# Kernel tuning notes

Hardware: AMD Instinct MI355X
Metric: run time of the kernel (lower is better)

## Reference

```python
"""Two-layer interleaved hybrid decoder trunk (causal).

Layer i uses token mixer (i mod 2): 0 -> chunked causal gMLP spatial gating,
1 -> sliding-window (128) grouped-query attention with learned per-head sinks
and partial rotary. Each layer is a macaron block:
  x += 1/2 * SwiGLU(RMSNorm(x))
  x += TokenMixer(RMSNorm(x))
  x += 1/2 * SwiGLU(RMSNorm(x))
  x += sigmoid(RMSNorm(x) @ W_gate) * (p[i] @ W_proj)      (per-layer embedding)
followed at the end by one final RMSNorm.

Inputs: x (BATCH, SEQ, D_MODEL) float32, p (DEPTH, BATCH, SEQ, 256) float32,
plus all weights. Output: (BATCH, SEQ, D_MODEL).
"""
import jax, jax.numpy as jnp
from jax import lax

D_MODEL = 2048
BATCH = 4
SEQ = 4096
DEPTH = 2

N_MIXERS = 2
N_GMLP_LAYERS = (DEPTH + 1) // 2
N_SWA_LAYERS = DEPTH // 2
D_FF = 5632
FFN_RESIDUAL_WEIGHT = 0.5
PLE_DIM = 256
RMS_EPS = 1e-6
LN_EPS = 1e-5
CHUNK = 128
GMLP_WIDTH = 2 * D_MODEL
GMLP_GROUPS = 16
GMLP_GROUP_DIM = GMLP_WIDTH // GMLP_GROUPS
N_Q_HEADS = 32
N_KV_HEADS = 4
HEAD_DIM = 64
Q_PER_KV = N_Q_HEADS // N_KV_HEADS
WINDOW = 128
ROPE_THETA = 500000.0
ROPE_DIM = HEAD_DIM // 4


def rms_norm(x, g):
    xf = x.astype(jnp.float32)
    y = xf * lax.rsqrt(jnp.mean(xf * xf, axis=-1, keepdims=True) + RMS_EPS)
    return (y * g.astype(jnp.float32)).astype(x.dtype)


def layer_norm(x, g, b):
    xf = x.astype(jnp.float32)
    mu = jnp.mean(xf, axis=-1, keepdims=True)
    var = jnp.mean(jnp.square(xf - mu), axis=-1, keepdims=True)
    y = (xf - mu) * lax.rsqrt(var + LN_EPS)
    return (y * g.astype(jnp.float32) + b.astype(jnp.float32)).astype(x.dtype)


def swiglu(h, w1, w3, w2):
    return (jax.nn.silu(h @ w1) * (h @ w3)) @ w2


def gmlp_chunk_mixer(h, w_in, ln_g, ln_b, w_s, b_s, w_out):
    """Causal chunked spatial gating: out = W_out (u * (W_s v + b)).
    w_s: (G, CHUNK, CHUNK) per channel group, lower-triangular incl. diagonal."""
    B, S, _ = h.shape
    z = jax.nn.gelu(h @ w_in, approximate=False)
    u, v = jnp.split(z, 2, axis=-1)
    v = layer_norm(v, ln_g, ln_b)
    v = v.reshape(B, S // CHUNK, CHUNK, GMLP_GROUPS, GMLP_GROUP_DIM)
    causal = jnp.tril(jnp.ones((CHUNK, CHUNK), dtype=bool))
    w = jnp.where(causal[None], w_s, jnp.zeros((), w_s.dtype))
    s = jnp.einsum('gts,bcsgd->bctgd', w, v) + b_s.T[:, :, None]
    gated = u * s.reshape(B, S, GMLP_WIDTH)
    return gated @ w_out


def rope_tables(S):
    inv_freq = ROPE_THETA ** (-jnp.arange(0, ROPE_DIM, 2, dtype=jnp.float32) / ROPE_DIM)
    ang = jnp.arange(S, dtype=jnp.float32)[:, None] * inv_freq[None, :]
    return jnp.cos(ang), jnp.sin(ang)


def apply_partial_rope(x, cos, sin):
    """x: (B,S,H,HEAD_DIM); rotate first ROPE_DIM dims (half-split pairs)."""
    half = ROPE_DIM // 2
    c = cos[:, None, :].astype(x.dtype)
    s = sin[:, None, :].astype(x.dtype)
    x1 = x[..., :half]
    x2 = x[..., half:ROPE_DIM]
    return jnp.concatenate([x1 * c - x2 * s, x2 * c + x1 * s, x[..., ROPE_DIM:]], axis=-1)


def swa_sink_attention(h, wq, bq, wk, bk, wv, bv, sinks, wo, bo):
    """Causal sliding-window GQA (window WINDOW incl. self) with per-head sink logits,
    evaluated on banded blocks: each 128-query block sees its own and the previous key block."""
    B, S, _ = h.shape
    NB = S // WINDOW
    q = (h @ wq + bq).reshape(B, S, N_Q_HEADS, HEAD_DIM)
    k = (h @ wk + bk).reshape(B, S, N_KV_HEADS, HEAD_DIM)
    v = (h @ wv + bv).reshape(B, S, N_KV_HEADS, HEAD_DIM)
    cos, sin = rope_tables(S)
    q = apply_partial_rope(q, cos, sin)
    k = apply_partial_rope(k, cos, sin)
    q = q.reshape(B, NB, WINDOW, N_KV_HEADS, Q_PER_KV, HEAD_DIM)
    k = k.reshape(B, NB, WINDOW, N_KV_HEADS, HEAD_DIM)
    v = v.reshape(B, NB, WINDOW, N_KV_HEADS, HEAD_DIM)
    pad = ((0, 0), (1, 0), (0, 0), (0, 0), (0, 0))
    kb = jnp.concatenate([jnp.pad(k, pad)[:, :-1], k], axis=2)
    vb = jnp.concatenate([jnp.pad(v, pad)[:, :-1], v], axis=2)
    scores = jnp.einsum('bnqkgd,bnskd->bnkgqs', q, kb).astype(jnp.float32) * (HEAD_DIM ** -0.5)
    qpos = jnp.arange(WINDOW)[:, None] + WINDOW
    kpos = jnp.arange(2 * WINDOW)[None, :]
    diff = qpos - kpos
    band = (diff >= 0) & (diff < WINDOW)
    has_prev = (jnp.arange(NB) > 0)[:, None, None]
    valid = jnp.where(has_prev, band[None], (band & (kpos >= WINDOW))[None])
    scores = jnp.where(valid[None, :, None, None], scores, -jnp.inf)
    sink = sinks.astype(jnp.float32).reshape(N_KV_HEADS, Q_PER_KV)[None, None, :, :, None, None]
    m = jnp.maximum(jnp.max(scores, axis=-1, keepdims=True), sink)
    e = jnp.exp(scores - m)
    denom = jnp.sum(e, axis=-1, keepdims=True) + jnp.exp(sink - m)
    probs = (e / denom).astype(vb.dtype)
    o = jnp.einsum('bnkgqs,bnskd->bnqkgd', probs, vb).reshape(B, S, N_Q_HEADS * HEAD_DIM)
    return o @ wo + bo


def per_layer_embedding(x, p_i, g, w_gate, w_proj):
    gate = jax.nn.sigmoid(rms_norm(x, g) @ w_gate)
    return gate * (p_i @ w_proj)


def setup_inputs(seed: int = 0) -> dict:
    key = jax.random.key(seed)
    ks = iter(jax.random.split(key, 40))
    f32 = jnp.float32

    def dense(shape, scale=1.0):
        return jax.random.normal(next(ks), shape, f32) * (scale * shape[-2] ** -0.5)

    def gain(shape):
        return 1.0 + 0.02 * jax.random.normal(next(ks), shape, f32)

    def bias(shape, s=0.02):
        return s * jax.random.normal(next(ks), shape, f32)

    out_scale = (2.0 * DEPTH) ** -0.5
    NA, NBL = N_GMLP_LAYERS, N_SWA_LAYERS
    QW = N_Q_HEADS * HEAD_DIM
    KW = N_KV_HEADS * HEAD_DIM
    return {
        "x": jax.random.normal(next(ks), (BATCH, SEQ, D_MODEL), f32),
        "p": jax.random.normal(next(ks), (DEPTH, BATCH, SEQ, PLE_DIM), f32),
        "ffn1_norm": gain((DEPTH, D_MODEL)),
        "ffn1_w1": dense((DEPTH, D_MODEL, D_FF)),
        "ffn1_w3": dense((DEPTH, D_MODEL, D_FF)),
        "ffn1_w2": dense((DEPTH, D_FF, D_MODEL), out_scale),
        "mix_norm": gain((DEPTH, D_MODEL)),
        "ffn2_norm": gain((DEPTH, D_MODEL)),
        "ffn2_w1": dense((DEPTH, D_MODEL, D_FF)),
        "ffn2_w3": dense((DEPTH, D_MODEL, D_FF)),
        "ffn2_w2": dense((DEPTH, D_FF, D_MODEL), out_scale),
        "ple_norm": gain((DEPTH, D_MODEL)),
        "ple_w_gate": dense((DEPTH, D_MODEL, D_MODEL)),
        "ple_w_proj": dense((DEPTH, PLE_DIM, D_MODEL), out_scale),
        "gmlp_w_in": dense((NA, D_MODEL, 2 * GMLP_WIDTH)),
        "gmlp_ln_g": gain((NA, GMLP_WIDTH)),
        "gmlp_ln_b": bias((NA, GMLP_WIDTH)),
        "gmlp_w_s": dense((NA, GMLP_GROUPS, CHUNK, CHUNK), 0.5),
        "gmlp_b_s": 1.0 + bias((NA, GMLP_GROUPS, CHUNK)),
        "gmlp_w_out": dense((NA, GMLP_WIDTH, D_MODEL), out_scale),
        "swa_wq": dense((NBL, D_MODEL, QW)),
        "swa_bq": bias((NBL, QW)),
        "swa_wk": dense((NBL, D_MODEL, KW)),
        "swa_bk": bias((NBL, KW)),
        "swa_wv": dense((NBL, D_MODEL, KW)),
        "swa_bv": bias((NBL, KW)),
        "swa_sinks": 0.5 * jax.random.normal(next(ks), (NBL, N_Q_HEADS), f32),
        "swa_wo": dense((NBL, QW, D_MODEL), out_scale),
        "swa_bo": bias((NBL, D_MODEL)),
        "final_norm": gain((D_MODEL,)),
    }


def reference(x, p, ffn1_norm, ffn1_w1, ffn1_w3, ffn1_w2, mix_norm,
              ffn2_norm, ffn2_w1, ffn2_w3, ffn2_w2,
              ple_norm, ple_w_gate, ple_w_proj,
              gmlp_w_in, gmlp_ln_g, gmlp_ln_b, gmlp_w_s, gmlp_b_s, gmlp_w_out,
              swa_wq, swa_bq, swa_wk, swa_bk, swa_wv, swa_bv, swa_sinks, swa_wo, swa_bo,
              final_norm):
    for i in range(DEPTH):
        x = x + FFN_RESIDUAL_WEIGHT * swiglu(rms_norm(x, ffn1_norm[i]), ffn1_w1[i], ffn1_w3[i], ffn1_w2[i])
        h = rms_norm(x, mix_norm[i])
        j = i // N_MIXERS
        if i % N_MIXERS == 0:
            x = x + gmlp_chunk_mixer(h, gmlp_w_in[j], gmlp_ln_g[j], gmlp_ln_b[j],
                                     gmlp_w_s[j], gmlp_b_s[j], gmlp_w_out[j])
        else:
            x = x + swa_sink_attention(h, swa_wq[j], swa_bq[j], swa_wk[j], swa_bk[j],
                                       swa_wv[j], swa_bv[j], swa_sinks[j], swa_wo[j], swa_bo[j])
        x = x + FFN_RESIDUAL_WEIGHT * swiglu(rms_norm(x, ffn2_norm[i]), ffn2_w1[i], ffn2_w3[i], ffn2_w2[i])
        x = x + per_layer_embedding(x, p[i], ple_norm[i], ple_w_gate[i], ple_w_proj[i])
    return rms_norm(x, final_norm)
```

## Files before the change

kernel.hip:

```cpp
#include <hip/hip_runtime.h>
#include <cstdio>
#include <cstdint>
#include <cmath>
namespace pg8 {
#define PG8_LAS __attribute__((address_space(3)))
typedef unsigned short bf16_t;
typedef short bf16x8 __attribute__((ext_vector_type(8)));
typedef float f32x4 __attribute__((ext_vector_type(4)));
typedef unsigned u32x4 __attribute__((ext_vector_type(4)));
constexpr int BM = 256, BK = 64, HALF = 128, HTB = HALF * BK * 2  , STAGE_BYTES = 8 * HTB, NXCD = 8, WGM = 8;

__host__ __device__ __forceinline__ int lds_byte(int r, int c) { const int st = (r >> 4) * 2 + (c >> 5), rr = r & 15, cc = c & 31, ob = rr * 64 + cc * 2; return st * 1024 + (ob ^ (((ob >> 9) & 1) << 5)); }
__host__ __device__ __forceinline__ void stage_rc(int b, int& R, int& C) { const int st = b / 1024, sb = b % 1024, swz = sb ^ (((sb >> 9) & 1) << 5); R = (st >> 1) * 16 + swz / 64; C = (st & 1) * 32 + (swz % 64) / 2; }
__host__ __device__ __forceinline__ int perm32(int rho) { const int n = rho >> 4, i = rho & 15; return 8 * (i >> 2) + 4 * n + (i & 3); }

struct Unit { int pm, pn; };
struct Gemm { const bf16_t* A; const bf16_t* Bt; int M, N, K, lda; size_t a_tstep; int a_blk, a_sh; };

struct StaticOrder {
    int nM, nN, nwg, G, c;
    __host__ __device__ void init(int M, int N, int G_, int c_) { nM = M / BM; nN = N / BM; nwg = nM * nN; G = G_; c = c_; }
    __host__ __device__ bool next(int i, Unit& u) const {
        const long L = (long)i * G + c; if (L >= nwg) return false;
        int wgid = (int)L; { const int q = nwg / NXCD, r = nwg % NXCD, xcd = wgid % NXCD, off = wgid / NXCD; wgid = (xcd < r ? xcd * (q + 1) : r * (q + 1) + (xcd - r) * q) + off; }
        const int nig = WGM * nN, gid = wgid / nig, fm = gid * WGM, gsz = (nM - fm) < WGM ? (nM - fm) : WGM;
        u.pm = fm + ((wgid % nig) % gsz); u.pn = (wgid % nig) / gsz; return true;
    }
    __device__ __forceinline__ void a_ready(const Unit&) const {}
    __device__ __forceinline__ void done(const Unit&) const {}
};

__device__ __forceinline__ unsigned cvt_pk_bf16(float lo, float hi) { unsigned r; asm volatile("v_cvt_pk_bf16_f32 %0, %1, %2" : "=v"(r) : "v"(lo), "v"(hi)); return r; }
typedef float f32x2 __attribute__((ext_vector_type(2)));
__device__ __forceinline__ f32x2 gelu_pk(f32x2 v) {
    const f32x2 av = __builtin_elementwise_abs(v), d = av * 0.2316418882f + 1.0f;
    f32x2 t; t.x = __builtin_amdgcn_rcpf(d.x); t.y = __builtin_amdgcn_rcpf(d.y);
    f32x2 q = t * 0.5307027145f + (-0.7265760135f); q = q * t + 0.7107068705f; q = q * t + (-0.142248368f); q = q * t + 0.127414796f; q = q * t;
    const f32x2 s = (v * v) * (-0.72134752044f);
    f32x2 e; e.x = __builtin_amdgcn_exp2f(s.x); e.y = __builtin_amdgcn_exp2f(s.y);
    const f32x2 m = v * (q * e), r = v - m;
    f32x2 o; o.x = v.x < 0.f ? m.x : r.x; o.y = v.y < 0.f ? m.y : r.y; return o;
}
constexpr int XD = 2048;
typedef unsigned u32x2 __attribute__((ext_vector_type(2)));
__device__ __forceinline__ float row_rstd(const float* ssqp, int row, int fq) {
    const f32x4* p = (const f32x4*)(ssqp + (size_t)row * 32 + fq * 8);
    const f32x4 a = p[0], b = p[1];
    float s = ((a[0] + a[1]) + (a[2] + a[3])) + ((b[0] + b[1]) + (b[2] + b[3]));
    s += __shfl_xor(s, 16); s += __shfl_xor(s, 32);
    return __builtin_amdgcn_rsqf(s * (1.0f / 2048.0f) + 1e-6f);
}
__device__ __forceinline__ float tile_rstd(const PG8_LAS float* rsl, const float* ssqp, int row, int fq) { return rsl ? rsl[row & (BM - 1)] : row_rstd(ssqp, row, fq); }
__device__ __forceinline__ float sigmoid_f(float z) { return __builtin_amdgcn_rcpf(1.0f + __builtin_amdgcn_exp2f(z * -1.4426950408889634f)); }
__device__ __forceinline__ u32x4 pack8(const f32x4& v0, const f32x4& v1) { u32x4 w; w.x = cvt_pk_bf16(v0[0], v0[1]); w.y = cvt_pk_bf16(v0[2], v0[3]); w.z = cvt_pk_bf16(v1[0], v1[1]); w.w = cvt_pk_bf16(v1[2], v1[3]); return w; }
__device__ __forceinline__ float bf_lo(unsigned w) { return __uint_as_float(w << 16); }
__device__ __forceinline__ float bf_hi(unsigned w) { return __uint_as_float(w & 0xffff0000u); }

struct EpiSwiGLU {
    static constexpr bool PERM = true, AFTER_DRAIN = false;
    bf16_t* H; size_t pstride; const float* ssqp; const PG8_LAS float* rsl;
    __device__ __forceinline__ void operator()(const f32x4 (&acc)[2][2][4][2], const Unit& u, int wr, int wc, int fr, int fq) const {
        const int row0 = u.pm * BM + wr * 64 + fr, col0 = u.pn * HALF + wc * 32 + 8 * fq;
        float rs[2][4];
#pragma unroll
        for (int ai = 0; ai < 2; ++ai) {
#pragma unroll
            for (int m = 0; m < 4; ++m) rs[ai][m] = tile_rstd(rsl, ssqp, row0 + ai * HALF + m * 16, fq);
            asm volatile("" ::: "memory"); }
        asm volatile("" ::: "memory");
#pragma unroll
        for (int ai = 0; ai < 2; ++ai)
#pragma unroll
            for (int m = 0; m < 4; ++m) { const int row = row0 + ai * HALF + m * 16; const float r = rs[ai][m];
                f32x4 h[2];
#pragma unroll
                for (int n = 0; n < 2; ++n) { const f32x4 a = acc[ai][0][m][n] * r, b = acc[ai][1][m][n] * r;
#pragma unroll
                    for (int e = 0; e < 4; ++e) h[n][e] = a[e] * b[e] * sigmoid_f(a[e]); }
                *(u32x4*)(H + (size_t)u.pm * pstride + (size_t)u.pn * 32768 + (size_t)(wr * 64 + fr + ai * HALF + m * 16) * HALF + wc * 32 + 8 * fq) = pack8(h[0], h[1]); }
    }
};
__device__ __forceinline__ void unpack8(const u32x4& w, f32x4& v0, f32x4& v1) { v0 = (f32x4){bf_lo(w.x), bf_hi(w.x), bf_lo(w.y), bf_hi(w.y)}; v1 = (f32x4){bf_lo(w.z), bf_hi(w.z), bf_lo(w.w), bf_hi(w.w)}; }
template <bool F32IN> struct EpiResid {
    static constexpr bool PERM = true, AFTER_DRAIN = false;
    static constexpr int NB = F32IN ? 2 : 4;
    const float* xin_f; const bf16_t* xin_b; bf16_t* xb; float* ssq_out; const float* bias; float alpha;
    __device__ __forceinline__ void operator()(const f32x4 (&acc)[2][2][4][2], const Unit& u, int wr, int wc, int fr, int fq) const {
        const int row0 = u.pm * BM + wr * 64 + fr, col0 = u.pn * BM + wc * 32 + 8 * fq;
        const size_t tb = (size_t)(u.pm * 8 + u.pn) * 65536 + wc * 32 + 8 * fq; const int rit0 = wr * 64 + fr;
        f32x4 bv[2][2];
#pragma unroll
        for (int bj = 0; bj < 2; ++bj)
#pragma unroll
            for (int n = 0; n < 2; ++n) bv[bj][n] = bias ? *(const f32x4*)(bias + col0 + bj * HALF + 4 * n) : (f32x4){0.f, 0.f, 0.f, 0.f};
#pragma unroll
        for (int ai = 0; ai < 2; ++ai)
#pragma unroll
          for (int mh = 0; mh < 4 / NB; ++mh) {
            f32x4 xv[NB][2][2]; u32x4 xw[NB][2];
#pragma unroll
            for (int mm = 0; mm < NB; ++mm)
#pragma unroll
                for (int bj = 0; bj < 2; ++bj) { const size_t off = (size_t)(row0 + ai * HALF + (NB * mh + mm) * 16) * XD + col0 + bj * HALF;
                    if constexpr (F32IN) { xv[mm][bj][0] = *(const f32x4*)(xin_f + off); xv[mm][bj][1] = *(const f32x4*)(xin_f + off + 4); }
                    else xw[mm][bj] = *(const u32x4*)(xin_b + tb + (size_t)(rit0 + ai * HALF + (NB * mh + mm) * 16) * BM + bj * HALF); }
            asm volatile("" ::: "memory");
#pragma unroll
            for (int mm = 0; mm < NB; ++mm) { const int m = NB * mh + mm; const int row = row0 + ai * HALF + m * 16; const size_t off = (size_t)row * XD + col0; float ss = 0.f;
#pragma unroll
                for (int bj = 0; bj < 2; ++bj) {
                    f32x4 x0, x1; if constexpr (F32IN) { x0 = xv[mm][bj][0]; x1 = xv[mm][bj][1]; } else unpack8(xw[mm][bj], x0, x1);
                    const f32x4 v0 = x0 + acc[ai][bj][m][0] * alpha + bv[bj][0], v1 = x1 + acc[ai][bj][m][1] * alpha + bv[bj][1];
                    *(u32x4*)(xb + tb + (size_t)(rit0 + ai * HALF + m * 16) * BM + bj * HALF) = pack8(v0, v1);
                    ss += (v0[0] * v0[0] + v0[1] * v0[1]) + (v0[2] * v0[2] + v0[3] * v0[3]) + (v1[0] * v1[0] + v1[1] * v1[1]) + (v1[2] * v1[2] + v1[3] * v1[3]); }
                ss += __shfl_xor(ss, 16); ss += __shfl_xor(ss, 32);
                if (fq == 0) ssq_out[(size_t)row * 32 + u.pn * 4 + wc] = ss; }
            asm volatile("" ::: "memory");
          }
    }
};
struct EpiGelu {
    static constexpr bool PERM = true, AFTER_DRAIN = false;
    bf16_t* Z; int ldz; const float* ssqp; float* vstat; const PG8_LAS float* rsl;
    __device__ __forceinline__ void operator()(const f32x4 (&acc)[2][2][4][2], const Unit& u, int wr, int wc, int fr, int fq) const {
        const int row0 = u.pm * BM + wr * 64 + fr, col0 = u.pn * BM + wc * 32 + 8 * fq;
        float rsv[2][4];
#pragma unroll
        for (int ai = 0; ai < 2; ++ai) {
#pragma unroll
            for (int m = 0; m < 4; ++m) rsv[ai][m] = tile_rstd(rsl, ssqp, row0 + ai * HALF + m * 16, fq);
            asm volatile("" ::: "memory"); }
        asm volatile("" ::: "memory");
#pragma unroll
        for (int ai = 0; ai < 2; ++ai)
#pragma unroll
            for (int m = 0; m < 4; ++m) { const int row = row0 + ai * HALF + m * 16; const float rs = rsv[ai][m]; float s1 = 0.f, s2 = 0.f;
#pragma unroll
                for (int bj = 0; bj < 2; ++bj) { f32x4 v0 = acc[ai][bj][m][0] * rs, v1 = acc[ai][bj][m][1] * rs;
                    const f32x2 a = gelu_pk((f32x2){v0[0], v0[1]}), b = gelu_pk((f32x2){v0[2], v0[3]}), c = gelu_pk((f32x2){v1[0], v1[1]}), d = gelu_pk((f32x2){v1[2], v1[3]});
                    v0 = (f32x4){a.x, a.y, b.x, b.y}; v1 = (f32x4){c.x, c.y, d.x, d.y};
                    *(u32x4*)(Z + (size_t)u.pm * 2097152 + (size_t)u.pn * 65536 + (size_t)(wr * 64 + fr + ai * HALF + m * 16) * BM + wc * 32 + 8 * fq + bj * HALF) = pack8(v0, v1);
                    s1 += ((v0[0] + v0[1]) + (v0[2] + v0[3])) + ((v1[0] + v1[1]) + (v1[2] + v1[3]));
                    s2 += (v0[0] * v0[0] + v0[1] * v0[1]) + (v0[2] * v0[2] + v0[3] * v0[3]) + (v1[0] * v1[0] + v1[1] * v1[1]) + (v1[2] * v1[2] + v1[3] * v1[3]); }
                if (u.pn >= 16) { s1 += __shfl_xor(s1, 16); s1 += __shfl_xor(s1, 32); s2 += __shfl_xor(s2, 16); s2 += __shfl_xor(s2, 32);
                    if (fq == 0) *(f32x2*)(vstat + ((size_t)row * 64 + (u.pn - 16) * 4 + wc) * 2) = (f32x2){s1, s2}; } }
    }
};
struct EpiQKV {
    static constexpr bool PERM = true, AFTER_DRAIN = false;
    bf16_t* O; int ldo; const float* ssqp; const float* bq; const float* bk; const float* bv; const PG8_LAS float* rsl;
    __device__ __forceinline__ void operator()(const f32x4 (&acc)[2][2][4][2], const Unit& u, int wr, int wc, int fr, int fq) const {
        const int row0 = u.pm * BM + wr * 64 + fr, cin = wc * 32 + 8 * fq, col0 = u.pn * BM + cin;
        const float* bp = bq ? (u.pn < 8 ? bq + u.pn * BM : (u.pn == 8 ? bk : bv)) + cin : nullptr;
        f32x4 bvv[2][2];
#pragma unroll
        for (int bj = 0; bj < 2; ++bj)
#pragma unroll
            for (int n = 0; n < 2; ++n) bvv[bj][n] = bp ? *(const f32x4*)(bp + bj * HALF + 4 * n) : (f32x4){0.f, 0.f, 0.f, 0.f};
#pragma unroll
        for (int ai = 0; ai < 2; ++ai) {
            float rsv[4];
#pragma unroll
            for (int m = 0; m < 4; ++m) rsv[m] = ssqp ? tile_rstd(rsl, ssqp, row0 + ai * HALF + m * 16, fq) : 1.0f;
            asm volatile("" ::: "memory");
#pragma unroll
            for (int m = 0; m < 4; ++m) { const int row = row0 + ai * HALF + m * 16; const float rs = rsv[m];
#pragma unroll
                for (int bj = 0; bj < 2; ++bj) *(u32x4*)(O + (size_t)row * ldo + col0 + bj * HALF) = pack8(acc[ai][bj][m][0] * rs + bvv[bj][0], acc[ai][bj][m][1] * rs + bvv[bj][1]); }
            asm volatile("" ::: "memory");
        }
    }
};
template <bool LAST> struct EpiPLE {
    static constexpr bool PERM = true, AFTER_DRAIN = false;
    const bf16_t* xin_b; float* xout_f; bf16_t* xb; float* ssq_out; const float* ssqp; const bf16_t* pj; const PG8_LAS float* rsl;
    __device__ __forceinline__ void operator()(const f32x4 (&acc)[2][2][4][2], const Unit& u, int wr, int wc, int fr, int fq) const {
        const int row0 = u.pm * BM + wr * 64 + fr, col0 = u.pn * BM + wc * 32 + 8 * fq;
        const size_t tb = (size_t)(u.pm * 8 + u.pn) * 65536 + wc * 32 + 8 * fq; const int rit0 = wr * 64 + fr;
#pragma unroll
        for (int ai = 0; ai < 2; ++ai)
#pragma unroll
            for (int mh = 0; mh < 2; ++mh) {
                float rsv[2];
#pragma unroll
                for (int mm = 0; mm < 2; ++mm) rsv[mm] = tile_rstd(rsl, ssqp, row0 + ai * HALF + (2 * mh + mm) * 16, fq);
                u32x4 xw[2][2], pv[2][2];
#pragma unroll
                for (int mm = 0; mm < 2; ++mm)
#pragma unroll
                    for (int bj = 0; bj < 2; ++bj) { const size_t off = (size_t)(row0 + ai * HALF + (2 * mh + mm) * 16) * XD + col0 + bj * HALF; xw[mm][bj] = *(const u32x4*)(xin_b + tb + (size_t)(rit0 + ai * HALF + (2 * mh + mm) * 16) * BM + bj * HALF); pv[mm][bj] = *(const u32x4*)(pj + off); }
                asm volatile("" ::: "memory");
#pragma unroll
                for (int mm = 0; mm < 2; ++mm) { const int m = 2 * mh + mm; const int row = row0 + ai * HALF + m * 16; const size_t off = (size_t)row * XD + col0; const float rs = rsv[mm]; float ss = 0.f;
#pragma unroll
                    for (int bj = 0; bj < 2; ++bj) { f32x4 x0, x1, p0, p1; unpack8(xw[mm][bj], x0, x1); unpack8(pv[mm][bj], p0, p1);
                        f32x4 v0, v1;
#pragma unroll
                        for (int e = 0; e < 4; ++e) { v0[e] = x0[e] + sigmoid_f(acc[ai][bj][m][0][e] * rs) * p0[e]; v1[e] = x1[e] + sigmoid_f(acc[ai][bj][m][1][e] * rs) * p1[e]; }
                        if constexpr (LAST) { *(f32x4*)(xout_f + off + bj * HALF) = v0; *(f32x4*)(xout_f + off + bj * HALF + 4) = v1; }
                        else *(u32x4*)(xb + tb + (size_t)(rit0 + ai * HALF + m * 16) * BM + bj * HALF) = pack8(v0, v1);
                        ss += (v0[0] * v0[0] + v0[1] * v0[1]) + (v0[2] * v0[2] + v0[3] * v0[3]) + (v1[0] * v1[0] + v1[1] * v1[1]) + (v1[2] * v1[2] + v1[3] * v1[3]); }
                    ss += __shfl_xor(ss, 16); ss += __shfl_xor(ss, 32);
                    if (fq == 0) ssq_out[(size_t)row * 32 + u.pn * 4 + wc] = ss; }
                asm volatile("" ::: "memory");
            }
    }
};

template <class Epi, class Sched, bool ALIGN_EPI = false, bool SP2 = false>
__device__ __forceinline__ void gemm_phase(PG8_LAS unsigned char* lds, const Gemm g, const Sched& S, const Epi& E) {
    const int tid = threadIdx.x, wid = __builtin_amdgcn_readfirstlane(tid >> 6), lane = tid & 63, wr = wid >> 2, wc = wid & 3, fr = lane & 15, fq = lane >> 4;
    const int K = g.K, nt = K / BK;
    unsigned voffA[2], voffB[2];
#pragma unroll
    for (int i = 0; i < 2; ++i) { int R, C; stage_rc(tid * 16 + i * 8192, R, C); const int Rb = Epi::PERM ? ((R & ~31) + perm32(R & 31)) : R;
        voffA[i] = (unsigned)(R * g.lda + C) * 2u; voffB[i] = (unsigned)(Rb * K + C) * 2u; }
    const size_t kstep = (size_t)(BK * 2);
    const size_t hstepA = (size_t)HALF * g.lda * 2, hstepB = (size_t)HALF * K * 2;
    const size_t tstepA = g.a_tstep ? g.a_tstep : 2 * hstepA, tstepB = 2 * hstepB;
    const unsigned ldsw = (unsigned)wid * 1024u;
    const int aoff = lds_byte(wr * 64 + fr, fq * 8), boff = lds_byte(wc * 32 + fr, fq * 8);
#define PG8_SA(b, h) (((b) * 2 + (h)) * HTB)
#define PG8_SB(b, h) ((4 + (b) * 2 + (h)) * HTB)
#define PG8_STAGE(bufoff, gbase, voff) do { _Pragma("unroll") for (int _i = 0; _i < 2; ++_i) \
        __builtin_amdgcn_global_load_lds((const unsigned*)((const char*)(gbase) + (voff)[_i]), (PG8_LAS unsigned*)(lds + (bufoff) + ldsw + _i * 8192), 16, 0, 0); } while (0)
#define PG8_LDA(dst, b, h) do { _Pragma("unroll") for (int m = 0; m < 4; ++m) _Pragma("unroll") for (int k = 0; k < 2; ++k) dst[m][k] = *(const PG8_LAS bf16x8*)(lds + PG8_SA(b, h) + aoff + m * 2048 + k * 1024); } while (0)
#define PG8_LDB(dst, b, h) do { _Pragma("unroll") for (int n = 0; n < 2; ++n) _Pragma("unroll") for (int k = 0; k < 2; ++k) dst[n][k] = *(const PG8_LAS bf16x8*)(lds + PG8_SB(b, h) + boff + n * 2048 + k * 1024); } while (0)
#define PG8_MMA(ai, bj, At, Bt) do { __builtin_amdgcn_s_setprio(1); _Pragma("unroll") for (int m = 0; m < 4; ++m) _Pragma("unroll") for (int n = 0; n < 2; ++n) _Pragma("unroll") for (int k = 0; k < 2; ++k) \
        acc[ai][bj][m][n] = __builtin_amdgcn_mfma_f32_16x16x32_bf16(Bt[n][k], At[m][k], acc[ai][bj][m][n], 0, 0, 0); __builtin_amdgcn_s_setprio(0); } while (0)
#define PG8_WAIT_V(n) asm volatile("s_waitcnt vmcnt(" #n ")" ::: "memory")
#define PG8_WAIT_L(n) asm volatile("s_waitcnt lgkmcnt(" #n ")" ::: "memory")
#define PG8_BAR __builtin_amdgcn_s_barrier()
#define PG8_SCHED __builtin_amdgcn_sched_barrier(0)
    Unit cur, nxt; int ui = 0;
    if (!S.next(0, cur)) return;
    f32x4 acc[2][2][4][2];
#pragma unroll
    for (int a = 0; a < 2; ++a)
#pragma unroll
        for (int b = 0; b < 2; ++b)
#pragma unroll
            for (int m = 0; m < 4; ++m)
#pragma unroll
                for (int n = 0; n < 2; ++n) acc[a][b][m][n] = (f32x4){0.f, 0.f, 0.f, 0.f};
    bf16x8 At[4][2], B0[2][2], B1[2][2];
    const char* cA = (const char*)g.A + (size_t)cur.pm * tstepA; const char* cB = (const char*)g.Bt + (size_t)cur.pn * tstepB;
    S.a_ready(cur);
    if constexpr (SP2) {
        PG8_STAGE(PG8_SB(0, 0), cB, voffB); PG8_STAGE(PG8_SB(0, 1), cB + hstepB, voffB); PG8_STAGE(PG8_SA(0, 0), cA, voffA); PG8_STAGE(PG8_SA(0, 1), cA + hstepA, voffA);
        if (wr == 1) PG8_BAR;
        PG8_WAIT_V(2); PG8_BAR;
        PG8_STAGE(PG8_SB(1, 0), cB + kstep, voffB); PG8_STAGE(PG8_SA(1, 0), cA + kstep, voffA); PG8_STAGE(PG8_SB(1, 1), cB + hstepB + kstep, voffB);
        PG8_WAIT_V(6); PG8_BAR;
    } else {
        PG8_STAGE(PG8_SB(0, 0), cB, voffB); PG8_STAGE(PG8_SA(0, 0), cA, voffA); PG8_STAGE(PG8_SB(0, 1), cB + hstepB, voffB); PG8_STAGE(PG8_SA(0, 1), cA + hstepA, voffA);
        if (wr == 1) PG8_BAR;
        PG8_WAIT_V(4); PG8_BAR;
        PG8_STAGE(PG8_SB(1, 0), cB + kstep, voffB); PG8_STAGE(PG8_SA(1, 0), cA + kstep, voffA); PG8_STAGE(PG8_SB(1, 1), cB + hstepB + kstep, voffB);
        PG8_WAIT_V(6); PG8_BAR;
    }
    for (;;) {
        const bool has_next = S.next(ui + 1, nxt);
        const char* nA = has_next ? (const char*)g.A + (size_t)nxt.pm * tstepA : cA; const char* nB = has_next ? (const char*)g.Bt + (size_t)nxt.pn * tstepB : cB;
        for (int t = 0; t < nt; t += 2) {
            const bool last = (t == nt - 2);
#define PG8_KOFFA(tt) (g.a_blk ? (size_t)((tt) >> g.a_sh) * (size_t)g.a_blk + (size_t)((tt) & ((1 << g.a_sh) - 1)) * kstep : (size_t)(tt) * kstep)
            const char* a1 = cA + PG8_KOFFA(t + 1);
            const char* a2 = last ? nA : cA + PG8_KOFFA(t + 2); const char* b2 = last ? nB : cB + (size_t)(t + 2) * kstep;
            const char* a3 = last ? nA + kstep : cA + PG8_KOFFA(t + 3); const char* b3 = b2 + kstep;
#undef PG8_KOFFA
            if (last && has_next) S.a_ready(nxt);
            if constexpr (SP2) {
            PG8_LDB(B0, 0, 0); PG8_LDB(B1, 0, 1); PG8_SCHED; PG8_LDA(At, 0, 0); PG8_STAGE(PG8_SA(1, 1), a1 + hstepA, voffA);
            PG8_WAIT_V(8); PG8_WAIT_L(0); PG8_BAR; PG8_MMA(0, 0, At, B0); PG8_MMA(0, 1, At, B1); PG8_BAR; PG8_SCHED;
            PG8_LDA(At, 0, 1); PG8_STAGE(PG8_SB(0, 0), b2, voffB); PG8_STAGE(PG8_SB(0, 1), b2 + hstepB, voffB); PG8_STAGE(PG8_SA(0, 0), a2, voffA);
            PG8_WAIT_V(8); PG8_WAIT_L(0); PG8_BAR; PG8_MMA(1, 0, At, B0); PG8_MMA(1, 1, At, B1); PG8_BAR; PG8_SCHED;
            PG8_LDB(B0, 1, 0); PG8_LDB(B1, 1, 1); PG8_SCHED; PG8_LDA(At, 1, 0); PG8_STAGE(PG8_SA(0, 1), a2 + hstepA, voffA);
            PG8_WAIT_V(8); PG8_WAIT_L(0); PG8_BAR; PG8_MMA(0, 0, At, B0); PG8_MMA(0, 1, At, B1); PG8_BAR; PG8_SCHED;
            PG8_LDA(At, 1, 1); PG8_STAGE(PG8_SB(1, 0), b3, voffB); PG8_STAGE(PG8_SB(1, 1), b3 + hstepB, voffB); PG8_STAGE(PG8_SA(1, 0), a3, voffA);
            PG8_WAIT_V(8); PG8_WAIT_L(0); PG8_BAR; PG8_MMA(1, 0, At, B0); PG8_MMA(1, 1, At, B1); PG8_BAR; PG8_SCHED;
            } else {
            PG8_LDB(B0, 0, 0); PG8_SCHED; PG8_LDA(At, 0, 0); PG8_STAGE(PG8_SA(1, 1), a1 + hstepA, voffA);
            PG8_WAIT_L(8); PG8_BAR; PG8_WAIT_L(0); PG8_MMA(0, 0, At, B0); PG8_BAR; PG8_SCHED;
            PG8_LDB(B1, 0, 1); PG8_STAGE(PG8_SB(0, 0), b2, voffB);
            PG8_BAR; PG8_WAIT_L(0); PG8_MMA(0, 1, At, B1); PG8_BAR;
            PG8_LDA(At, 0, 1); PG8_STAGE(PG8_SA(0, 0), a2, voffA);
            PG8_BAR; PG8_WAIT_L(0); PG8_MMA(1, 0, At, B0); PG8_BAR; PG8_SCHED;
            PG8_STAGE(PG8_SB(0, 1), b2 + hstepB, voffB);
            PG8_WAIT_V(6); PG8_BAR; PG8_MMA(1, 1, At, B1); PG8_BAR;
            PG8_LDB(B0, 1, 0); PG8_SCHED; PG8_LDA(At, 1, 0); PG8_STAGE(PG8_SA(0, 1), a2 + hstepA, voffA);
            PG8_WAIT_L(8); PG8_BAR; PG8_WAIT_L(0); PG8_MMA(0, 0, At, B0); PG8_BAR; PG8_SCHED;
            PG8_LDB(B1, 1, 1); PG8_STAGE(PG8_SB(1, 0), b3, voffB);
            PG8_BAR; PG8_WAIT_L(0); PG8_MMA(0, 1, At, B1); PG8_BAR;
            PG8_LDA(At, 1, 1); PG8_STAGE(PG8_SA(1, 0), a3, voffA);
            PG8_BAR; PG8_WAIT_L(0); PG8_MMA(1, 0, At, B0); PG8_BAR; PG8_SCHED;
            PG8_STAGE(PG8_SB(1, 1), b3 + hstepB, voffB);
            PG8_WAIT_V(6); PG8_BAR; PG8_MMA(1, 1, At, B1); PG8_BAR;
            }
        }
        if constexpr (ALIGN_EPI) { if (wr == 0) PG8_BAR; }
        if constexpr (!Epi::AFTER_DRAIN) { E(acc, cur, wr, wc, fr, fq); S.done(cur); }
        if (!has_next) break;
#pragma unroll
        for (int a = 0; a < 2; ++a)
#pragma unroll
            for (int b = 0; b < 2; ++b)
#pragma unroll
                for (int m = 0; m < 4; ++m)
// ... 361 lines not shown
#pragma unroll
              for (int e = 0; e < 4; ++e) { const float xa = bflo(w0[e]), xb = bfhi(w0[e]), pa = bflo(pw[e]), pb = bfhi(pw[e]);
                  rw[e] = pk2(xa * cs[2 * e] + sg * pa * sn[2 * e], xb * cs[2 * e + 1] + sg * pb * sn[2 * e + 1]); }
              if (fq < 2) w0 = rw;
              qf[0] = __builtin_bit_cast(bf16x8, w0); qf[1] = __builtin_bit_cast(bf16x8, w1); }
            if (a < 7) ATT_LOAD_Q(a + 1);
            f32x4 sc[10];
#pragma unroll
            for (int j = 0; j < 10; ++j) { const LAS bf16* kp = Kl + ((a + j) * 16 + fr) * KP + fq * 8;
                f32x4 z = (f32x4){0.f, 0.f, 0.f, 0.f};
                z = __builtin_amdgcn_mfma_f32_16x16x32_bf16(*(const LAS bf16x8*)kp, qf[0], z, 0, 0, 0);
                z = __builtin_amdgcn_mfma_f32_16x16x32_bf16(*(const LAS bf16x8*)(kp + 32), qf[1], z, 0, 0, 0);
                sc[j] = z; }
            const int qpos = 128 + qi; float mx = -INFINITY;
#pragma unroll
            for (int j = 0; j < 10; ++j)
#pragma unroll
                for (int e = 0; e < 4; ++e) { const int kpos = (a + j) * 16 + 4 * fq + e; const bool valid = (kpos <= qpos) && (kpos > qpos - 128) && (nb > 0 || kpos >= 128);
                    const float sv = valid ? sc[j][e] * 0.125f : -INFINITY; sc[j][e] = sv; mx = fmaxf(mx, sv); }
            mx = fmaxf(mx, __shfl_xor(mx, 16)); mx = fmaxf(mx, __shfl_xor(mx, 32)); mx = fmaxf(mx, sink);
            float l = 0.f;
#pragma unroll
            for (int j = 0; j < 10; ++j)
#pragma unroll
                for (int e = 0; e < 4; ++e) { const float p = __expf(sc[j][e] - mx); sc[j][e] = p; l += p; }
            l += __shfl_xor(l, 16); l += __shfl_xor(l, 32); l += __expf(sink - mx);
            const float rl = 1.0f / l;
            f32x4 oacc[4];
#pragma unroll
            for (int c = 0; c < 4; ++c) oacc[c] = (f32x4){0.f, 0.f, 0.f, 0.f};
#pragma unroll
            for (int j2 = 0; j2 < 5; ++j2) {
                u32x4 pwv; pwv.x = pk2(sc[2 * j2][0], sc[2 * j2][1]); pwv.y = pk2(sc[2 * j2][2], sc[2 * j2][3]); pwv.z = pk2(sc[2 * j2 + 1][0], sc[2 * j2 + 1][1]); pwv.w = pk2(sc[2 * j2 + 1][2], sc[2 * j2 + 1][3]);
                const bf16x8 pf = __builtin_bit_cast(bf16x8, pwv);
#pragma unroll
                for (int c = 0; c < 4; ++c) { const LAS bf16* vp = Vl + ((a + 2 * j2) * 16 + 4 * fq + q4) * KP + 16 * c + 4 * p4;
                    const s16x4 lo = tr_read(vp), hi = tr_read(vp + 16 * KP);
                    const bf16x8 vf = (bf16x8){lo[0], lo[1], lo[2], lo[3], hi[0], hi[1], hi[2], hi[3]};
                    oacc[c] = __builtin_amdgcn_mfma_f32_16x16x32_bf16(vf, pf, oacc[c], 0, 0, 0); }
            }
            bf16* op = O + qrow * D + (qrow >> 8) * adjo + qh * 64 + 4 * fq;
#pragma unroll
            for (int c = 0; c < 4; ++c) { u32x2 w; w.x = pk2(oacc[c][0] * rl, oacc[c][1] * rl); w.y = pk2(oacc[c][2] * rl, oacc[c][3] * rl); *(u32x2*)(op + 16 * c) = w; }
        }
        __syncthreads();
        idx = nidx;
    }
#undef ATT_LOAD_KV
#undef ATT_LOAD_Q
}

__device__ __forceinline__ void final_phase(float* x, const float* ssq, const float* gn, bool team) {
    const int tid = threadIdx.x, lane = tid & 63, wave = tid >> 6; const int gw = blockIdx.x * 8 + wave, NGW = gridDim.x * 8;
    const int mbeg = team ? my_pm() * 256 + (int)(blockIdx.x >> 6) * 64 + wave : gw, mend = team ? my_pm() * 256 + (int)(blockIdx.x >> 6) * 64 + 64 : M, mstep = team ? 8 : NGW;
    for (int m = mbeg; m < mend; m += mstep) { float s = ssq[(size_t)m * 32 + (lane & 31)];
#pragma unroll
        for (int o = 1; o < 32; o <<= 1) s += __shfl_xor(s, o);
        const float rs = __builtin_amdgcn_rsqf(s * (1.0f / D) + 1e-6f); f32x4* xr = (f32x4*)(x + (size_t)m * D) + lane; const f32x4* gr = (const f32x4*)gn + lane;
#pragma unroll
        for (int j = 0; j < 8; ++j) xr[64 * j] = xr[64 * j] * rs * gr[64 * j]; }
}

__device__ __forceinline__ const LAS float* stage_rstd(LAS unsigned char* lds, const float* ssqp, int N) {
    if (gridDim.x != 256) return nullptr;
    pg8::StaticOrder S; S.init(M, N, 256, blockIdx.x); pg8::Unit u; if (!S.next(0, u)) return nullptr;
    LAS float* RS = (LAS float*)(lds + 131072 + 2048);
    const int t = threadIdx.x;
    if (t < 256) { const f32x4* p = (const f32x4*)(ssqp + (size_t)(u.pm * 256 + t) * 32); float sm = 0.f;
#pragma unroll
        for (int j = 0; j < 8; ++j) { const f32x4 v = p[j]; sm += (v[0] + v[1]) + (v[2] + v[3]); }
        RS[t] = __builtin_amdgcn_rsqf(sm * (1.0f / D) + 1e-6f); }
    __syncthreads();
    return RS;
}
#define IN(k) (lo <= (k) && (k) < hi)
#define SEAM(k) do { if (IN(k) && IN((k) + 1)) xcd_barrier(bar); } while (0)
#define SEAM_T(k) do { if (IN(k) && IN((k) + 1)) { if (T.on) team_barrier(T); else xcd_barrier(bar); } } while (0)
template <int F, int L> __device__ __forceinline__ void ph_ffn_up(const Args& a, LAS unsigned char* lds) {
    unsigned char* ws = a.ws;
    pg8::Gemm g{(const bf16*)(ws + WS_XB0), (const bf16*)(ws + WS_W13 + (size_t)(F * 2 + L) * SZ_W13), M, 2 * FF, D, 256, (size_t)256 * D * 2, 131072, 2}; pg8::StaticOrder S; S.init(M, 2 * FF, gridDim.x, blockIdx.x);
    pg8::EpiSwiGLU E{(bf16*)(ws + WS_BIG), h_pstride(), (const float*)(ws + WS_SS0), stage_rstd(lds, (const float*)(ws + WS_SS0), 2 * FF)};
    pg8::gemm_phase<pg8::EpiSwiGLU, pg8::StaticOrder, true, true>(lds, g, S, E);
}
template <int L> __device__ __forceinline__ void ph_ple_proj(const Args& a, LAS unsigned char* lds, int nvirt = 1) {
    unsigned char* ws = a.ws;
    pg8::Gemm g{(const bf16*)(ws + WS_PB) + (size_t)L * M * PLE, (const bf16*)(ws + WS_WP + (size_t)L * SZ_WP), M, D, PLE, PLE};
    pg8::EpiQKV E{(bf16*)(ws + WS_PJ), D, nullptr, nullptr, nullptr, nullptr, nullptr};
    for (int v = 0; v < nvirt; ++v) { pg8::StaticOrder S; S.init(M, D, gridDim.x, (int)blockIdx.x - 128 * v);
        pg8::gemm_phase<pg8::EpiQKV, pg8::StaticOrder, true, true>(lds, g, S, E); }
}
template <int F, int L> __device__ __forceinline__ void ph_ffn_down(const Args& a, LAS unsigned char* lds) {
    unsigned char* ws = a.ws;
    pg8::Gemm g{(const bf16*)(ws + WS_BIG), (const bf16*)(ws + WS_W2 + (size_t)(F * 2 + L) * SZ_W2), M, D, FF, 128, h_pstride() * 2, 65536, 1}; pg8::StaticOrder S; S.init(M, D, gridDim.x, blockIdx.x);
    constexpr bool FIRST = (F == 0 && L == 0);
    pg8::EpiResid<FIRST> E{a.in[0], (const bf16*)(ws + WS_XB0), (bf16*)(ws + WS_XB1), (float*)(ws + WS_SS1), nullptr, 0.5f};
    pg8::gemm_phase<pg8::EpiResid<FIRST>, pg8::StaticOrder, true, true>(lds, g, S, E);
}
template <int L> __device__ __forceinline__ void ph_mix_out(const Args& a, LAS unsigned char* lds) {
    unsigned char* ws = a.ws;
    pg8::Gemm g = (L == 0) ? pg8::Gemm{(const bf16*)(ws + WS_BIG), (const bf16*)(ws + WS_WOUT), M, D, GW, 256, (size_t)4 << 20, 131072, 2}
                           : pg8::Gemm{(const bf16*)(ws + WS_BIG) + (team_mode() ? (size_t)256 * QKVW + arena_adj(D) : (size_t)M * QKVW), (const bf16*)(ws + WS_WO), M, D, D, D};
    pg8::StaticOrder S; S.init(M, D, gridDim.x, blockIdx.x);
    pg8::EpiResid<false> E{nullptr, (const bf16*)(ws + WS_XB1), (bf16*)(ws + WS_XB0), (float*)(ws + WS_SS0), L == 0 ? nullptr : a.in[28], 1.0f};
    pg8::gemm_phase<pg8::EpiResid<false>, pg8::StaticOrder, true, true>(lds, g, S, E);
}
template <int L> __device__ __forceinline__ void ph_mix_in(const Args& a, LAS unsigned char* lds, bool pp_here) {
    unsigned char* ws = a.ws;
    if constexpr (L == 0) {
        pg8::Gemm g{(const bf16*)(ws + WS_XB1), (const bf16*)(ws + WS_WIN), M, 2 * GW, D, 256, (size_t)256 * D * 2, 131072, 2}; pg8::StaticOrder S; S.init(M, 2 * GW, gridDim.x, blockIdx.x);
        pg8::EpiGelu E{(bf16*)(ws + WS_BIG), 2 * GW, (const float*)(ws + WS_SS1), (float*)(ws + WS_VSTAT), stage_rstd(lds, (const float*)(ws + WS_SS1), 2 * GW)};
        pg8::gemm_phase<pg8::EpiGelu, pg8::StaticOrder, true, true>(lds, g, S, E);
    } else {
        pg8::Gemm g{(const bf16*)(ws + WS_XB1), (const bf16*)(ws + WS_WQKV), M, QKVW, D, 256, (size_t)256 * D * 2, 131072, 2}; pg8::StaticOrder S; S.init(M, QKVW, gridDim.x, blockIdx.x);
        pg8::EpiQKV E{(bf16*)(ws + WS_BIG) + arena_adj(QKVW), QKVW, (const float*)(ws + WS_SS1), a.in[21], a.in[23], a.in[25], stage_rstd(lds, (const float*)(ws + WS_SS1), QKVW)};
        pg8::gemm_phase<pg8::EpiQKV, pg8::StaticOrder, true, true>(lds, g, S, E);
        if (pp_here && blockIdx.x >= 128) ph_ple_proj<L>(a, lds, 2);
    }
}
template <int L> __device__ __forceinline__ void ph_ple_gate(const Args& a, LAS unsigned char* lds) {
    unsigned char* ws = a.ws;
    pg8::Gemm g{(const bf16*)(ws + WS_XB1), (const bf16*)(ws + WS_WG + (size_t)L * SZ_WG), M, D, D, 256, (size_t)256 * D * 2, 131072, 2}; pg8::StaticOrder S; S.init(M, D, gridDim.x, blockIdx.x);
    pg8::EpiPLE<(L == 1)> E{(const bf16*)(ws + WS_XB1), a.out, (bf16*)(ws + WS_XB0), (float*)(ws + WS_SS0), (const float*)(ws + WS_SS1), (const bf16*)(ws + WS_PJ), stage_rstd(lds, (const float*)(ws + WS_SS1), D)};
    pg8::gemm_phase<pg8::EpiPLE<(L == 1)>, pg8::StaticOrder, true, true>(lds, g, S, E);
}
template <int L> __device__ __forceinline__ void layer(const Args& a, LAS unsigned char* lds, const int lo, const int hi, const XcdBarrier& bar, const Team& T) {
    constexpr int P = 1 + 8 * L; unsigned char* ws = a.ws;
    if (IN(P + 0)) ph_ffn_up<0, L>(a, lds);
    SEAM_T(P + 0);
    if (IN(P + 1)) ph_ffn_down<0, L>(a, lds);
    SEAM_T(P + 1);
    const bool pp_in_qkv = (L == 1) && T.on;
    if (IN(P + 2)) ph_mix_in<L>(a, lds, pp_in_qkv);
    SEAM(P + 2);
    if (IN(P + 3)) {
        if constexpr (L == 0) spatial_phase(lds, (const bf16*)(ws + WS_BIG), (bf16*)(ws + WS_BIG), (const float*)(ws + WS_VSTAT), a.in[15], a.in[16], a.in[17], a.in[18]);
        else attn_phase(lds, (const bf16*)(ws + WS_BIG), (bf16*)(ws + WS_BIG) + (team_mode() ? (size_t)256 * QKVW : (size_t)M * QKVW), (const float*)(ws + WS_ROPE), a.in[26]);
    }
    SEAM(P + 3);
    if (IN(P + 4)) ph_mix_out<L>(a, lds);
    SEAM_T(P + 4);
    if (IN(P + 5)) { ph_ffn_up<1, L>(a, lds); if (!pp_in_qkv) ph_ple_proj<L>(a, lds); }
    SEAM_T(P + 5);
    if (IN(P + 6)) ph_ffn_down<1, L>(a, lds);
    SEAM_T(P + 6);
    if (IN(P + 7)) ph_ple_gate<L>(a, lds);
    SEAM_T(P + 7);
}
__global__ void __launch_bounds__(512, 2) mega_fwd(Args a) {
    extern __shared__ __attribute__((aligned(16))) unsigned char lds_raw[];
    LAS unsigned char* lds = (LAS unsigned char*)lds_raw;
    const int lo = a.lo, hi = a.hi;
    unsigned* barw = (unsigned*)(a.ws + WS_CTL);
    volatile LAS unsigned* MISC = (volatile LAS unsigned*)(lds + MISC_OFF);
    if (threadIdx.x < 16) MISC[threadIdx.x] = 0u;
    if (IN(0)) {
        if (blockIdx.x == 0) for (int i = threadIdx.x; i < 8192; i += 512) __hip_atomic_store(barw + i, 0u, __ATOMIC_RELAXED, __HIP_MEMORY_SCOPE_AGENT);
        if (threadIdx.x == 0) __hip_atomic_store(barw + 8192 + blockIdx.x, xb_xcc_id() + 1u, __ATOMIC_RELAXED, __HIP_MEMORY_SCOPE_AGENT);
        p0_prologue(a, lds);
    }
    __syncthreads();
    XcdBarrier bar; bar.bar = barw; bar.x = 0; bar.st = nullptr;
    Team T; T.on = false; T.same = false; T.pm = my_pm(); T.j = blockIdx.x >> 6; T.cnt = barw + 4096 + 64 * T.pm; T.tmo = barw;
    if (IN(0) && IN(1)) { cg::this_grid().sync(); bar = xcd_barrier_post(barw, MISC + 8);
        if (team_mode() && lo == 0 && hi == NPHASE) {
            if (threadIdx.x == 0) { const unsigned me = xb_xcc_id() + 1u; bool sm = true;
#pragma unroll
                for (int j = 0; j < 4; ++j) sm = sm && (xb_ld(barw + 8192 + (blockIdx.x & 63) + 64 * j) == me);
                MISC[12] = sm ? 1u : 0u; }
            __syncthreads();
            T.on = true; T.same = MISC[12] != 0u; } }
    layer<0>(a, lds, lo, hi, bar, T);
    layer<1>(a, lds, lo, hi, bar, T);
    if (IN(NPHASE - 1)) final_phase(a.out, (const float*)(a.ws + WS_SS0), a.in[29], T.on);
}
#undef IN
#undef SEAM
#undef SEAM_T

extern "C" void kernel_launch(void* const* d_in, const int* in_sizes, int n_in, void* d_out, int out_size, void* d_ws, size_t ws_size, hipStream_t stream) {
    static int grid = 0;
    if (grid == 0) {
        if (n_in != 30 || in_sizes[0] != M * D || out_size != M * D || ws_size < WS_END) { fprintf(stderr, "kernel_launch: unexpected shapes / workspace (n_in %d, in0 %d, out %d, ws %zu, need %zu)\n", n_in, n_in > 0 ? in_sizes[0] : -1, out_size, ws_size, (size_t)WS_END); grid = -1; return; }
        int dev = 0, cus = 0, per_cu = 0;
        if (hipGetDevice(&dev) != hipSuccess || hipDeviceGetAttribute(&cus, hipDeviceAttributeMultiprocessorCount, dev) != hipSuccess) { grid = -1; return; }
        if (hipFuncSetAttribute((const void*)mega_fwd, hipFuncAttributeMaxDynamicSharedMemorySize, LDS_BYTES) != hipSuccess) { fprintf(stderr, "kernel_launch: hipFuncSetAttribute failed\n"); grid = -1; return; }
        if (hipOccupancyMaxActiveBlocksPerMultiprocessor(&per_cu, (const void*)mega_fwd, 512, LDS_BYTES) != hipSuccess || per_cu < 1) { fprintf(stderr, "kernel_launch: occupancy query says %d blocks per CU\n", per_cu); per_cu = 1; }
        (void)hipGetLastError();
        grid = cus * (per_cu > 1 ? 1 : per_cu);
    }
    if (grid < 0) return;
    Args a{};
    for (int i = 0; i < 30; ++i) a.in[i] = (const float*)d_in[i];
    a.out = (float*)d_out; a.ws = (unsigned char*)d_ws;
    for (int j = 0; j < 8; ++j) a.invf[j] = (float)pow(500000.0, -(double)(2 * j) / 16.0);
#if MK_MULTI
    for (int ph = 0; ph < NPHASE; ++ph) { a.lo = ph; a.hi = ph + 1; hipLaunchKernelGGL(mega_fwd, dim3(grid), dim3(512), LDS_BYTES, stream, a); }
#else
    a.lo = 0; a.hi = NPHASE;
    void* args[] = {&a};
    hipError_t e = hipLaunchCooperativeKernel((const void*)mega_fwd, dim3(grid), dim3(512), args, LDS_BYTES, stream);
    if (e != hipSuccess) fprintf(stderr, "kernel_launch: cooperative launch failed: %s (grid %d)\n", hipGetErrorString(e), grid);
#endif
}
```

Baseline: 5.564 ms.

## Batch residual loads, use inline-asm LDS staging, drop PLE-proj overlap in QKV

The bf16-input residual epilogue now issues eight row-group loads at once instead of four, so more global loads are in flight before use. This costs extra registers. The global-to-LDS staging macro switches from the builtin to hand-written inline assembly that sets m0 and issues global_load_lds_dwordx4 directly, presumably to cut address and m0 setup overhead. The PLE projection for layer 1 no longer runs on spare blocks during the QKV phase and always runs after ffn2-up. This simplifies scheduling but gives up that overlap.

Result: no change. 5.496 ms (-1.2%).

```diff
diff --git a/kernel.hip b/kernel.hip
--- a/kernel.hip
+++ b/kernel.hip
@@ -83,7 +83,7 @@
 __device__ __forceinline__ void unpack8(const u32x4& w, f32x4& v0, f32x4& v1) { v0 = (f32x4){bf_lo(w.x), bf_hi(w.x), bf_lo(w.y), bf_hi(w.y)}; v1 = (f32x4){bf_lo(w.z), bf_hi(w.z), bf_lo(w.w), bf_hi(w.w)}; }
 template <bool F32IN> struct EpiResid {
     static constexpr bool PERM = true, AFTER_DRAIN = false;
-    static constexpr int NB = F32IN ? 2 : 4;
+    static constexpr int NB = F32IN ? 2 : 8;
     const float* xin_f; const bf16_t* xin_b; bf16_t* xb; float* ssq_out; const float* bias; float alpha;
     __device__ __forceinline__ void operator()(const f32x4 (&acc)[2][2][4][2], const Unit& u, int wr, int wc, int fr, int fq) const {
         const int row0 = u.pm * BM + wr * 64 + fr, col0 = u.pn * BM + wc * 32 + 8 * fq;
@@ -94,19 +94,17 @@
 #pragma unroll
             for (int n = 0; n < 2; ++n) bv[bj][n] = bias ? *(const f32x4*)(bias + col0 + bj * HALF + 4 * n) : (f32x4){0.f, 0.f, 0.f, 0.f};
 #pragma unroll
-        for (int ai = 0; ai < 2; ++ai)
-#pragma unroll
-          for (int mh = 0; mh < 4 / NB; ++mh) {
-            f32x4 xv[NB][2][2]; u32x4 xw[NB][2];
+        for (int bt = 0; bt < 8 / NB; ++bt) {
+            f32x4 xv[F32IN ? NB : 1][2][2]; u32x4 xw[F32IN ? 1 : NB][2];
 #pragma unroll
             for (int mm = 0; mm < NB; ++mm)
 #pragma unroll
-                for (int bj = 0; bj < 2; ++bj) { const size_t off = (size_t)(row0 + ai * HALF + (NB * mh + mm) * 16) * XD + col0 + bj * HALF;
-                    if constexpr (F32IN) { xv[mm][bj][0] = *(const f32x4*)(xin_f + off); xv[mm][bj][1] = *(const f32x4*)(xin_f + off + 4); }
-                    else xw[mm][bj] = *(const u32x4*)(xin_b + tb + (size_t)(rit0 + ai * HALF + (NB * mh + mm) * 16) * BM + bj * HALF); }
+                for (int bj = 0; bj < 2; ++bj) { const int rg = NB * bt + mm;
+                    if constexpr (F32IN) { const size_t off = (size_t)(row0 + (rg >> 2) * HALF + (rg & 3) * 16) * XD + col0 + bj * HALF; xv[mm][bj][0] = *(const f32x4*)(xin_f + off); xv[mm][bj][1] = *(const f32x4*)(xin_f + off + 4); }
+                    else xw[mm][bj] = *(const u32x4*)(xin_b + tb + (size_t)(rit0 + (rg >> 2) * HALF + (rg & 3) * 16) * BM + bj * HALF); }
             asm volatile("" ::: "memory");
 #pragma unroll
-            for (int mm = 0; mm < NB; ++mm) { const int m = NB * mh + mm; const int row = row0 + ai * HALF + m * 16; const size_t off = (size_t)row * XD + col0; float ss = 0.f;
+            for (int mm = 0; mm < NB; ++mm) { const int rg = NB * bt + mm, ai = rg >> 2, m = rg & 3; const int row = row0 + ai * HALF + m * 16; float ss = 0.f;
 #pragma unroll
                 for (int bj = 0; bj < 2; ++bj) {
                     f32x4 x0, x1; if constexpr (F32IN) { x0 = xv[mm][bj][0]; x1 = xv[mm][bj][1]; } else unpack8(xw[mm][bj], x0, x1);
@@ -116,7 +114,7 @@
                 ss += __shfl_xor(ss, 16); ss += __shfl_xor(ss, 32);
                 if (fq == 0) ssq_out[(size_t)row * 32 + u.pn * 4 + wc] = ss; }
             asm volatile("" ::: "memory");
-          }
+        }
     }
 };
 struct EpiGelu {
@@ -222,8 +220,8 @@
     const int aoff = lds_byte(wr * 64 + fr, fq * 8), boff = lds_byte(wc * 32 + fr, fq * 8);
 #define PG8_SA(b, h) (((b) * 2 + (h)) * HTB)
 #define PG8_SB(b, h) ((4 + (b) * 2 + (h)) * HTB)
-#define PG8_STAGE(bufoff, gbase, voff) do { _Pragma("unroll") for (int _i = 0; _i < 2; ++_i) \
-        __builtin_amdgcn_global_load_lds((const unsigned*)((const char*)(gbase) + (voff)[_i]), (PG8_LAS unsigned*)(lds + (bufoff) + ldsw + _i * 8192), 16, 0, 0); } while (0)
+#define PG8_STAGE(bufoff, gbase, voff) do { const unsigned long long gb_ = (unsigned long long)(gbase); _Pragma("unroll") for (int _i = 0; _i < 2; ++_i) { unsigned keep_; \
+        asm volatile("s_mov_b32 m0, %2\n\ts_nop 0\n\tglobal_load_lds_dwordx4 %0, %1" : : "v"((voff)[_i]), "s"(gb_), "s"((unsigned)(size_t)(lds + (bufoff) + ldsw + _i * 8192)) : "memory", "m0"); (void)keep_; } } while (0)
 #define PG8_LDA(dst, b, h) do { _Pragma("unroll") for (int m = 0; m < 4; ++m) _Pragma("unroll") for (int k = 0; k < 2; ++k) dst[m][k] = *(const PG8_LAS bf16x8*)(lds + PG8_SA(b, h) + aoff + m * 2048 + k * 1024); } while (0)
 #define PG8_LDB(dst, b, h) do { _Pragma("unroll") for (int n = 0; n < 2; ++n) _Pragma("unroll") for (int k = 0; k < 2; ++k) dst[n][k] = *(const PG8_LAS bf16x8*)(lds + PG8_SB(b, h) + boff + n * 2048 + k * 1024); } while (0)
 #define PG8_MMA(ai, bj, At, Bt) do { __builtin_amdgcn_s_setprio(1); _Pragma("unroll") for (int m = 0; m < 4; ++m) _Pragma("unroll") for (int n = 0; n < 2; ++n) _Pragma("unroll") for (int k = 0; k < 2; ++k) \
@@ -751,12 +749,11 @@
     pg8::EpiSwiGLU E{(bf16*)(ws + WS_BIG), h_pstride(), (const float*)(ws + WS_SS0), stage_rstd(lds, (const float*)(ws + WS_SS0), 2 * FF)};
     pg8::gemm_phase<pg8::EpiSwiGLU, pg8::StaticOrder, true, true>(lds, g, S, E);
 }
-template <int L> __device__ __forceinline__ void ph_ple_proj(const Args& a, LAS unsigned char* lds, int nvirt = 1) {
+template <int L> __device__ __forceinline__ void ph_ple_proj(const Args& a, LAS unsigned char* lds) {
     unsigned char* ws = a.ws;
-    pg8::Gemm g{(const bf16*)(ws + WS_PB) + (size_t)L * M * PLE, (const bf16*)(ws + WS_WP + (size_t)L * SZ_WP), M, D, PLE, PLE};
+    pg8::Gemm g{(const bf16*)(ws + WS_PB) + (size_t)L * M * PLE, (const bf16*)(ws + WS_WP + (size_t)L * SZ_WP), M, D, PLE, PLE}; pg8::StaticOrder S; S.init(M, D, gridDim.x, blockIdx.x);
     pg8::EpiQKV E{(bf16*)(ws + WS_PJ), D, nullptr, nullptr, nullptr, nullptr, nullptr};
-    for (int v = 0; v < nvirt; ++v) { pg8::StaticOrder S; S.init(M, D, gridDim.x, (int)blockIdx.x - 128 * v);
-        pg8::gemm_phase<pg8::EpiQKV, pg8::StaticOrder, true, true>(lds, g, S, E); }
+    pg8::gemm_phase<pg8::EpiQKV, pg8::StaticOrder, true, true>(lds, g, S, E);
 }
 template <int F, int L> __device__ __forceinline__ void ph_ffn_down(const Args& a, LAS unsigned char* lds) {
     unsigned char* ws = a.ws;
@@ -773,7 +770,7 @@
     pg8::EpiResid<false> E{nullptr, (const bf16*)(ws + WS_XB1), (bf16*)(ws + WS_XB0), (float*)(ws + WS_SS0), L == 0 ? nullptr : a.in[28], 1.0f};
     pg8::gemm_phase<pg8::EpiResid<false>, pg8::StaticOrder, true, true>(lds, g, S, E);
 }
-template <int L> __device__ __forceinline__ void ph_mix_in(const Args& a, LAS unsigned char* lds, bool pp_here) {
+template <int L> __device__ __forceinline__ void ph_mix_in(const Args& a, LAS unsigned char* lds) {
     unsigned char* ws = a.ws;
     if constexpr (L == 0) {
         pg8::Gemm g{(const bf16*)(ws + WS_XB1), (const bf16*)(ws + WS_WIN), M, 2 * GW, D, 256, (size_t)256 * D * 2, 131072, 2}; pg8::StaticOrder S; S.init(M, 2 * GW, gridDim.x, blockIdx.x);
@@ -783,7 +780,6 @@
         pg8::Gemm g{(const bf16*)(ws + WS_XB1), (const bf16*)(ws + WS_WQKV), M, QKVW, D, 256, (size_t)256 * D * 2, 131072, 2}; pg8::StaticOrder S; S.init(M, QKVW, gridDim.x, blockIdx.x);
         pg8::EpiQKV E{(bf16*)(ws + WS_BIG) + arena_adj(QKVW), QKVW, (const float*)(ws + WS_SS1), a.in[21], a.in[23], a.in[25], stage_rstd(lds, (const float*)(ws + WS_SS1), QKVW)};
         pg8::gemm_phase<pg8::EpiQKV, pg8::StaticOrder, true, true>(lds, g, S, E);
-        if (pp_here && blockIdx.x >= 128) ph_ple_proj<L>(a, lds, 2);
     }
 }
 template <int L> __device__ __forceinline__ void ph_ple_gate(const Args& a, LAS unsigned char* lds) {
@@ -798,8 +794,7 @@
     SEAM_T(P + 0);
     if (IN(P + 1)) ph_ffn_down<0, L>(a, lds);
     SEAM_T(P + 1);
-    const bool pp_in_qkv = (L == 1) && T.on;
-    if (IN(P + 2)) ph_mix_in<L>(a, lds, pp_in_qkv);
+    if (IN(P + 2)) ph_mix_in<L>(a, lds);
     SEAM(P + 2);
     if (IN(P + 3)) {
         if constexpr (L == 0) spatial_phase(lds, (const bf16*)(ws + WS_BIG), (bf16*)(ws + WS_BIG), (const float*)(ws + WS_VSTAT), a.in[15], a.in[16], a.in[17], a.in[18]);
@@ -808,7 +803,7 @@
     SEAM(P + 3);
     if (IN(P + 4)) ph_mix_out<L>(a, lds);
     SEAM_T(P + 4);
-    if (IN(P + 5)) { ph_ffn_up<1, L>(a, lds); if (!pp_in_qkv) ph_ple_proj<L>(a, lds); }
+    if (IN(P + 5)) { ph_ffn_up<1, L>(a, lds); ph_ple_proj<L>(a, lds); }
     SEAM_T(P + 5);
     if (IN(P + 6)) ph_ffn_down<1, L>(a, lds);
     SEAM_T(P + 6);
```
